# Kernel optimization log

Measured on AMD Instinct MI355X. Metric: run time of the kernel, lower is better.

Reference implementation:

```python
import math
import jax, jax.numpy as jnp
from jax import lax

D_MODEL = 2048
BATCH = 1
SEQ = 16384
DEPTH = 2

ATT_HEADS = 8
ATT_QK_DIM = 64
ATT_V_DIM = 2 * ATT_QK_DIM
ATT_WIDTH = ATT_HEADS * ATT_V_DIM
Q_BLOCK = 128
ROPE_THETA = 500000.0
ROT_DIM = ATT_QK_DIM // 4
POOL_WINDOWS = (2, 4, 8, 16)
N_POOL = len(POOL_WINDOWS)
POOL_CH = 128
POOL_WIDTH = N_POOL * POOL_CH
SSM_GROUP_CH = 16
SSM_WIDTH = 512
SSM_GROUPS = SSM_WIDTH // SSM_GROUP_CH
SSM_STATE = 64
D_FF = 4 * D_MODEL
N_BRANCH = 3
DEEPNORM_ALPHA = (2.0 * DEPTH) ** 0.25
DEEPNORM_BETA = (8.0 * DEPTH) ** -0.25
LN_EPS = 1e-5

Q_COLS = ATT_HEADS * 2 * ATT_QK_DIM
K_COLS = ATT_HEADS * 2 * ATT_QK_DIM
V_COLS = ATT_HEADS * ATT_V_DIM
GATE_COLS = N_BRANCH * D_MODEL
IN_COLS = Q_COLS + K_COLS + V_COLS + POOL_WIDTH + SSM_WIDTH + GATE_COLS
SPLITS = [Q_COLS, Q_COLS + K_COLS, Q_COLS + K_COLS + V_COLS,
          Q_COLS + K_COLS + V_COLS + POOL_WIDTH,
          Q_COLS + K_COLS + V_COLS + POOL_WIDTH + SSM_WIDTH]


def layer_norm(x, g, b):
    xf = x.astype(jnp.float32)
    mu = jnp.mean(xf, axis=-1, keepdims=True)
    var = jnp.mean(jnp.square(xf - mu), axis=-1, keepdims=True)
    return ((xf - mu) * lax.rsqrt(var + LN_EPS)).astype(x.dtype) * g + b


def rotary_tables(positions):
    inv_freq = ROPE_THETA ** (-jnp.arange(0, ROT_DIM, 2, dtype=jnp.float32) / ROT_DIM)
    ang = positions.astype(jnp.float32)[..., None] * inv_freq
    return jnp.cos(ang)[:, :, None, None, :], jnp.sin(ang)[:, :, None, None, :]


def apply_partial_rotary(t, cos, sin):
    half = ROT_DIM // 2
    tr = t[..., :ROT_DIM].astype(jnp.float32)
    t1, t2 = tr[..., :half], tr[..., half:]
    rot = jnp.concatenate([t1 * cos - t2 * sin, t2 * cos + t1 * sin], axis=-1).astype(t.dtype)
    return jnp.concatenate([rot, t[..., ROT_DIM:]], axis=-1)


def diff_attention(q, k, v, lam):
    bsz, s = q.shape[0], q.shape[1]
    nb = s // Q_BLOCK
    scale = 1.0 / math.sqrt(ATT_QK_DIM)
    k1, k2 = k[..., 0, :], k[..., 1, :]
    qb1 = jnp.moveaxis(q[..., 0, :].reshape(bsz, nb, Q_BLOCK, ATT_HEADS, ATT_QK_DIM), 1, 0)
    qb2 = jnp.moveaxis(q[..., 1, :].reshape(bsz, nb, Q_BLOCK, ATT_HEADS, ATT_QK_DIM), 1, 0)
    kpos = jnp.arange(s)
    neg = jnp.finfo(jnp.float32).min

    def block(args):
        i, a1, a2 = args
        qpos = i * Q_BLOCK + jnp.arange(Q_BLOCK)
        mask = (kpos[None, :] <= qpos[:, None])[None, None]
        s1 = jnp.einsum('bqhd,bkhd->bhqk', a1, k1).astype(jnp.float32) * scale
        s2 = jnp.einsum('bqhd,bkhd->bhqk', a2, k2).astype(jnp.float32) * scale
        p1 = jax.nn.softmax(jnp.where(mask, s1, neg), axis=-1)
        p2 = jax.nn.softmax(jnp.where(mask, s2, neg), axis=-1)
        attn = (p1 - lam * p2).astype(v.dtype)
        return jnp.einsum('bhqk,bkhd->bqhd', attn, v)

    out = lax.map(block, (jnp.arange(nb), qb1, qb2))
    return jnp.moveaxis(out, 0, 1).reshape(bsz, s, ATT_HEADS, ATT_V_DIM)


def multiscale_pool(u, w_pool, pool_scale):
    bsz, s, _ = u.shape
    uf = u.astype(jnp.float32).reshape(bsz, s, N_POOL, POOL_CH)
    cs0 = jnp.concatenate([jnp.zeros((bsz, 1, N_POOL, POOL_CH), jnp.float32),
                           jnp.cumsum(uf, axis=1)], axis=1)
    t = jnp.arange(s)
    outs = []
    for g, w in enumerate(POOL_WINDOWS):
        lo = jnp.pad(cs0[:, :, g], ((0, 0), (w - 1, 0), (0, 0)))[:, :s]
        cnt = jnp.minimum(t + 1, w).astype(jnp.float32)[None, :, None]
        outs.append((cs0[:, 1:, g] - lo) / cnt - uf[:, :, g])
    pooled = jnp.stack(outs, axis=2).astype(u.dtype)
    mixed = jnp.einsum('bsgc,gcd->bsgd', pooled, w_pool)
    return mixed.reshape(bsz, s, POOL_WIDTH) * pool_scale


def s5_ssm(u, a_re, a_im, log_dt, b_re, b_im, c_re, c_im, d_skip):
    f32 = jnp.float32
    bsz, s, _ = u.shape
    uf = u.astype(f32).reshape(bsz, s, SSM_GROUPS, SSM_GROUP_CH)
    ar, ai = a_re.astype(f32), a_im.astype(f32)
    dt = jnp.exp(log_dt.astype(f32))[:, None]
    mag = jnp.exp(ar * dt)
    ab_re, ab_im = mag * jnp.cos(ai * dt), mag * jnp.sin(ai * dt)
    den = ar * ar + ai * ai
    nr, ni = ab_re - 1.0, ab_im
    f_re = (nr * ar + ni * ai) / den
    f_im = (ni * ar - nr * ai) / den
    br, bi = b_re.astype(f32), b_im.astype(f32)
    bb_re = f_re[..., None] * br - f_im[..., None] * bi
    bb_im = f_re[..., None] * bi + f_im[..., None] * br
    bu_re = jnp.einsum('bsgh,gph->bsgp', uf, bb_re)
    bu_im = jnp.einsum('bsgh,gph->bsgp', uf, bb_im)
    a_re_t = jnp.broadcast_to(ab_re, bu_re.shape)
    a_im_t = jnp.broadcast_to(ab_im, bu_im.shape)

    def combine(e1, e2):
        a1r, a1i, b1r, b1i = e1
        a2r, a2i, b2r, b2i = e2
        return (a2r * a1r - a2i * a1i, a2r * a1i + a2i * a1r,
                a2r * b1r - a2i * b1i + b2r, a2r * b1i + a2i * b1r + b2i)

    _, _, xr, xi = lax.associative_scan(combine, (a_re_t, a_im_t, bu_re, bu_im), axis=1)
    y = (jnp.einsum('bsgp,ghp->bsgh', xr, c_re.astype(f32))
         - jnp.einsum('bsgp,ghp->bsgh', xi, c_im.astype(f32))
         + d_skip.astype(f32).reshape(SSM_GROUPS, SSM_GROUP_CH) * uf)
    return y.reshape(bsz, s, SSM_WIDTH).astype(u.dtype)


def setup_inputs(seed: int = 0) -> dict:
    key = jax.random.key(seed)
    ks = jax.random.split(key, 32)
    L = DEPTH

    def nrm(k, shape, scale):
        return jax.random.normal(k, shape, jnp.float32) * scale

    n_idx = jnp.arange(SSM_STATE, dtype=jnp.float32)
    return {
        "x": nrm(ks[0], (BATCH, SEQ, D_MODEL), 1.0),
        "positions": jnp.broadcast_to(jnp.arange(SEQ, dtype=jnp.int32)[None, :], (BATCH, SEQ)),
        "ln_in_g": 1.0 + nrm(ks[1], (D_MODEL,), 0.02),
        "ln_in_b": nrm(ks[2], (D_MODEL,), 0.02),
        "w_in": nrm(ks[3], (L, D_MODEL, IN_COLS), D_MODEL ** -0.5),
        "b_gate": nrm(ks[4], (L, GATE_COLS), 0.02),
        "lam_q1": nrm(ks[5], (L, ATT_QK_DIM), 0.1),
        "lam_k1": nrm(ks[6], (L, ATT_QK_DIM), 0.1),
        "lam_q2": nrm(ks[7], (L, ATT_QK_DIM), 0.1),
        "lam_k2": nrm(ks[8], (L, ATT_QK_DIM), 0.1),
        "subln_g": 1.0 + nrm(ks[9], (L, ATT_V_DIM), 0.02),
        "pool_w": nrm(ks[10], (L, N_POOL, POOL_CH, POOL_CH), POOL_CH ** -0.5),
        "pool_scale": 1.0 + nrm(ks[11], (L, POOL_WIDTH), 0.02),
        "ssm_a_re": -0.5 * jnp.exp(nrm(ks[12], (L, SSM_GROUPS, SSM_STATE), 0.01)),
        "ssm_a_im": math.pi * n_idx + nrm(ks[13], (L, SSM_GROUPS, SSM_STATE), 0.01),
        "ssm_log_dt": jax.random.uniform(ks[14], (L, SSM_GROUPS), jnp.float32,
                                         math.log(1e-3), math.log(1e-1)),
        "ssm_b_re": nrm(ks[15], (L, SSM_GROUPS, SSM_STATE, SSM_GROUP_CH), (2.0 * SSM_GROUP_CH) ** -0.5),
        "ssm_b_im": nrm(ks[16], (L, SSM_GROUPS, SSM_STATE, SSM_GROUP_CH), (2.0 * SSM_GROUP_CH) ** -0.5),
        "ssm_c_re": nrm(ks[17], (L, SSM_GROUPS, SSM_GROUP_CH, SSM_STATE), 0.5),
        "ssm_c_im": nrm(ks[18], (L, SSM_GROUPS, SSM_GROUP_CH, SSM_STATE), 0.5),
        "ssm_d": nrm(ks[19], (L, SSM_WIDTH), 1.0),
        "glu_w": nrm(ks[20], (L, SSM_WIDTH, SSM_WIDTH), SSM_WIDTH ** -0.5),
        "glu_b": nrm(ks[21], (L, SSM_WIDTH), 0.02),
        "proj_attn": nrm(ks[22], (L, ATT_WIDTH, D_MODEL), ATT_WIDTH ** -0.5),
        "proj_pool": nrm(ks[23], (L, POOL_WIDTH, D_MODEL), POOL_WIDTH ** -0.5),
        "proj_ssm": nrm(ks[24], (L, SSM_WIDTH, D_MODEL), SSM_WIDTH ** -0.5),
        "w_out": nrm(ks[25], (L, D_MODEL, D_MODEL), DEEPNORM_BETA * D_MODEL ** -0.5),
        "ln1_g": 1.0 + nrm(ks[26], (L, D_MODEL), 0.02),
        "ln1_b": nrm(ks[27], (L, D_MODEL), 0.02),
        "w_up": nrm(ks[28], (L, D_MODEL, D_FF), D_MODEL ** -0.5),
        "w_down": nrm(ks[29], (L, D_FF, D_MODEL), DEEPNORM_BETA * D_FF ** -0.5),
        "ln2_g": 1.0 + nrm(ks[30], (L, D_MODEL), 0.02),
        "ln2_b": nrm(ks[31], (L, D_MODEL), 0.02),
    }


def reference(x, positions, ln_in_g, ln_in_b, w_in, b_gate, lam_q1, lam_k1, lam_q2, lam_k2,
              subln_g, pool_w, pool_scale, ssm_a_re, ssm_a_im, ssm_log_dt, ssm_b_re, ssm_b_im,
              ssm_c_re, ssm_c_im, ssm_d, glu_w, glu_b, proj_attn, proj_pool, proj_ssm, w_out,
              ln1_g, ln1_b, w_up, w_down, ln2_g, ln2_b):
    bsz, s, _ = x.shape
    h = layer_norm(x, ln_in_g, ln_in_b)
    cos, sin = rotary_tables(positions)
    for l in range(DEPTH):
        lam_init = 0.8 - 0.6 * math.exp(-0.3 * l)
        proj = h @ w_in[l]
        q, k, v, u_pool, u_ssm, g = jnp.split(proj, SPLITS, axis=-1)
        gates = jax.nn.sigmoid(g + b_gate[l]).reshape(bsz, s, N_BRANCH, D_MODEL)

        q = apply_partial_rotary(q.reshape(bsz, s, ATT_HEADS, 2, ATT_QK_DIM), cos, sin)
        k = apply_partial_rotary(k.reshape(bsz, s, ATT_HEADS, 2, ATT_QK_DIM), cos, sin)
        v = v.reshape(bsz, s, ATT_HEADS, ATT_V_DIM)
        f32 = jnp.float32
        lam = (jnp.exp(jnp.sum(lam_q1[l].astype(f32) * lam_k1[l].astype(f32)))
               - jnp.exp(jnp.sum(lam_q2[l].astype(f32) * lam_k2[l].astype(f32))) + lam_init)
        o = diff_attention(q, k, v, lam)
        of = o.astype(f32)
        o = (of * lax.rsqrt(jnp.mean(of * of, axis=-1, keepdims=True) + LN_EPS)).astype(x.dtype)
        y_attn = (o * subln_g[l] * (1.0 - lam_init)).reshape(bsz, s, ATT_WIDTH)

        y_pool = multiscale_pool(u_pool, pool_w[l], pool_scale[l])

        y_s = jax.nn.gelu(s5_ssm(u_ssm, ssm_a_re[l], ssm_a_im[l], ssm_log_dt[l], ssm_b_re[l],
                                 ssm_b_im[l], ssm_c_re[l], ssm_c_im[l], ssm_d[l]))
        y_ssm = y_s * jax.nn.sigmoid(y_s @ glu_w[l] + glu_b[l])

        merged = (gates[:, :, 0] * (y_attn @ proj_attn[l])
                  + gates[:, :, 1] * (y_pool @ proj_pool[l])
                  + gates[:, :, 2] * (y_ssm @ proj_ssm[l]))
        h = layer_norm(DEEPNORM_ALPHA * h + merged @ w_out[l], ln1_g[l], ln1_b[l])

        ff = jnp.square(jax.nn.relu(h @ w_up[l])) @ w_down[l]
        h = layer_norm(DEEPNORM_ALPHA * h + ff, ln2_g[l], ln2_b[l])
    return h
```

## Files before the change

### kernel.hip

```cpp
#include <hip/hip_runtime.h>
#include <hip/hip_cooperative_groups.h>
#include <hip/hip_bf16.h>
#include <cstdio>
#include <cstdint>
#include <cmath>
namespace cg = cooperative_groups;
namespace pg8 {
#define PG8_LAS __attribute__((address_space(3)))
typedef unsigned short bf16_t;
typedef short bf16x8 __attribute__((ext_vector_type(8)));
typedef float f32x4 __attribute__((ext_vector_type(4)));
typedef unsigned u32x4 __attribute__((ext_vector_type(4)));
constexpr int BM = 256, BK = 64, HALF = 128, HTB = HALF * BK * 2  , STAGE_BYTES = 8 * HTB, NXCD = 8, WGM = 8;

__host__ __device__ __forceinline__ int lds_byte(int r, int c) { const int st = (r >> 4) * 2 + (c >> 5), rr = r & 15, cc = c & 31, ob = rr * 64 + cc * 2; return st * 1024 + (ob ^ (((ob >> 9) & 1) << 5)); }
__host__ __device__ __forceinline__ void stage_rc(int b, int& R, int& C) { const int st = b / 1024, sb = b % 1024, swz = sb ^ (((sb >> 9) & 1) << 5); R = (st >> 1) * 16 + swz / 64; C = (st & 1) * 32 + (swz % 64) / 2; }
__host__ __device__ __forceinline__ int perm32(int rho) { const int n = rho >> 4, i = rho & 15; return 8 * (i >> 2) + 4 * n + (i & 3); }

struct Unit { int pm, pn; };
struct Gemm { const bf16_t* A; const bf16_t* Bt; int M, N, K; };

struct StaticOrder {
    int nM, nN, nwg, G, c;
    __host__ __device__ void init(int M, int N, int G_, int c_) { nM = M / BM; nN = N / BM; nwg = nM * nN; G = G_; c = c_; }
// ... 515 lines not shown
    GAPB2(o[2]=__builtin_amdgcn_mfma_f32_32x32x16_bf16(PAF(1),VFR(1),o[2],0,0,0), C1,4); \
    GAPB2(o[3]=__builtin_amdgcn_mfma_f32_32x32x16_bf16(PAF(1),VFR(5),o[3],0,0,0), C1,6); \
    GAPB2(o[2]=__builtin_amdgcn_mfma_f32_32x32x16_bf16(PAF(2),VFR(2),o[2],0,0,0), C1,8); \
    GAPB2(o[3]=__builtin_amdgcn_mfma_f32_32x32x16_bf16(PAF(2),VFR(6),o[3],0,0,0), C1,10); \
    GAPB2(o[2]=__builtin_amdgcn_mfma_f32_32x32x16_bf16(PAF(3),VFR(3),o[2],0,0,0), C1,12); \
    GAPB2(o[3]=__builtin_amdgcn_mfma_f32_32x32x16_bf16(PAF(3),VFR(7),o[3],0,0,0), C1,14); \
    }while(0)
  int t=1;
  #undef CMASK
  #define CMASK(P0,P1,t) do{}while(0)
  for(;t+5<NT;t+=2){
    STEP(pB0,pB1,pA0,pA1,t,true,true,true);     WAIT_BAR(3); RESC(); ROT();
    STEP(pA0,pA1,pB0,pB1,t+1,true,true,true);   WAIT_BAR(3); RESC(); ROT();
  }
  #undef CMASK
  #define CMASK(P0,P1,t) do{int jb_=(t)-(NT-4); if(jb_>=0)cmask(P0,P1,jb_,qrel,hi);}while(0)
  #define ENDW(tt) do{ if((tt)+3<NT){WAIT_BAR(3);} else if((tt)+2<NT){WAIT_BAR(2);} else {WAIT_BAR(0);} }while(0)
  for(;t+1<NT;t+=2){
    STEP(pB0,pB1,pA0,pA1,t,(t+3<NT),(t+1<NT),(t+1<NT));       ENDW(t);   RESC(); ROT();
    STEP(pA0,pA1,pB0,pB1,t+1,(t+4<NT),(t+2<NT),(t+2<NT));     ENDW(t+1); RESC(); ROT();
  }
  STEP(pB0,pB1,pA0,pA1,NT-1,false,false,false); RESC();
  { float sacc=pB0[0]+pB0[1]; _Pragma("unroll") for(int r=2;r<16;++r)sacc+=pB0[r]; _Pragma("unroll") for(int r=0;r<16;++r)sacc+=pB1[r]; l_reg+=sacc;
    pw0=(u32x4){PKW(pB0,0),PKW(pB0,2),PKW(pB0,4),PKW(pB0,6)};pw1=(u32x4){PKW(pB0,8),PKW(pB0,10),PKW(pB0,12),PKW(pB0,14)};pw2=(u32x4){PKW(pB1,0),PKW(pB1,2),PKW(pB1,4),PKW(pB1,6)};pw3=(u32x4){PKW(pB1,8),PKW(pB1,10),PKW(pB1,12),PKW(pB1,14)};
    SBAR(); pv(o,vb0+2*sl_cur,PAF(0),PAF(1),PAF(2),PAF(3)); }
  #undef PKW
  #undef PAF
  #undef VFR
  #undef PIN
  #undef MX3
  #undef GAPA
  #undef GAPB
  #undef EX
  #undef VRD
  #undef KRD
  #undef VRD2
  #undef GAPB2
  #undef STEP
  #undef ENDW
  {auto rr=__builtin_amdgcn_permlane32_swap(__float_as_uint(l_reg),__float_as_uint(l_reg),false,false);l_reg=__uint_as_float(rr[0])+__uint_as_float(rr[1]);}
  if(hi==0)wsf[32+r32]=l_reg;asm volatile("s_waitcnt lgkmcnt(0)":::"memory");
  float rli[16];
  #pragma unroll
  for(int r=0;r<16;++r)rli[r]=__builtin_amdgcn_rcpf(wsf[32+crow(r,hi)]);
  bf16*Ow=O+(long)(q0+wid*QBLK)*DM+vcol;
  { bf16*stg=(bf16*)(shm+LDS_OST)+wid*4096;
    #pragma unroll
    for(int r=0;r<16;++r){const int orow=crow(r,hi);
      #pragma unroll
      for(int d0=0;d0<4;++d0)stg[orow*128+d0*32+r32]=__float2bfloat16(o[d0][r]*rli[r]);}
    asm volatile("s_waitcnt lgkmcnt(0)":::"memory");
    #pragma unroll
    for(int i=0;i<8;++i){const int row=i*4+(lane>>4),ch=lane&15; const u32x4 v=*(const u32x4*)(stg+row*128+ch*8); ATTN_STORE16(Ow+(long)row*DM+ch*8,v);} }
  asm volatile("s_waitcnt lgkmcnt(0)\n\ts_barrier":::"memory");
  #undef DMA_K
  #undef DMA_V
  #undef CMASK
  #undef START
  #undef RESC
  #undef ROT
}
constexpr int ATTN_LDS_BYTES=LDS_BYTES;
#undef SBAR
#undef WAIT_BAR
}
constexpr int S = 16384, DMODEL = 2048, DEPTH = 2, INC = 10240, DFF = 8192;
constexpr float LN_EPS = 1e-5f;
constexpr float DN_ALPHA = 1.4142135623730951f;
constexpr int NWAVES = 8, NTHREADS = 512;
constexpr int LDS_BYTES = 147456;
constexpr int NPH = 1 + 10 * DEPTH;
#ifndef MK_ONE_LAUNCH
#define MK_ONE_LAUNCH 1
#endif

typedef unsigned short bf16;
typedef unsigned v4u __attribute__((ext_vector_type(4)));
typedef unsigned v2u __attribute__((ext_vector_type(2)));
typedef float f32x4 __attribute__((ext_vector_type(4)));
#define LAS __attribute__((address_space(3)))

constexpr size_t MiB = 1u << 20;
constexpr size_t WS_WIN = 0, WS_WUP = 40 * MiB, WS_WDN = 72 * MiB, WS_WOUT = 104 * MiB, WS_PCAT = 112 * MiB, WS_GLU = 120 * MiB, WS_PBD = 120 * MiB + 512 * 1024,
                 WS_ROT = 121 * MiB, WS_CS = 122 * MiB, WS_HB = 128 * MiB, WS_Y = 192 * MiB, WS_Q = 288 * MiB, WS_K = 320 * MiB, WS_V = 352 * MiB,
                 WS_UP = 384 * MiB, WS_YS = WS_UP, WS_US = 400 * MiB, WS_POOLED = 416 * MiB, WS_G = 432 * MiB, WS_END = 624 * MiB,
                 WS_MERGED = WS_Q  , WS_HID = 288 * MiB  ;

__device__ __forceinline__ unsigned f2bf(float f) { unsigned u = __builtin_bit_cast(unsigned, f); return (u + 0x7fffu + ((u >> 16) & 1u)) >> 16; }
__device__ __forceinline__ unsigned pk2(float lo, float hi) { return f2bf(lo) | (f2bf(hi) << 16); }
__device__ __forceinline__ float bflo(unsigned w) { return __uint_as_float(w << 16); }
__device__ __forceinline__ float bfhi(unsigned w) { return __uint_as_float(w & 0xffff0000u); }
__device__ __forceinline__ float wave_sum(float v) {
#pragma unroll
    for (int o = 1; o < 64; o <<= 1) v += __shfl_xor(v, o);
    return v;
}

__device__ __forceinline__ void transpose_item(const float* W, int N, bf16* WT, int ldt, int koff, LAS float* scr, int item, int lane) {
    const int nblk = N / 64, kb = item / nblk, nb = item % nblk, k0 = 64 * kb, n0 = 64 * nb;
    const float* src = W + (size_t)k0 * N + n0 + lane;
#pragma unroll
    for (int h = 0; h < 2; ++h) {
        float tmp[32];
#pragma unroll
        for (int i = 0; i < 32; ++i) tmp[i] = src[(size_t)(32 * h + i) * N];
#pragma unroll
        for (int i = 0; i < 32; ++i) scr[(32 * h + i) * 65 + lane] = tmp[i];
    }
    asm volatile("s_waitcnt lgkmcnt(0)" ::: "memory");
    const int c = lane & 7;
#pragma unroll
    for (int j = 0; j < 8; ++j) { const int n = (lane >> 3) + 8 * j; const LAS float* s = scr + (8 * c) * 65 + n;
        v4u o; o.x = pk2(s[0 * 65], s[1 * 65]); o.y = pk2(s[2 * 65], s[3 * 65]); o.z = pk2(s[4 * 65], s[5 * 65]); o.w = pk2(s[6 * 65], s[7 * 65]);
        *(v4u*)(WT + (size_t)(n0 + n) * ldt + koff + k0 + 8 * c) = o; }
    asm volatile("s_waitcnt lgkmcnt(0)" ::: "memory");
}

struct Args { const void* in[33]; float* out; unsigned char* ws; int ph_lo, ph_hi; };

__device__ __forceinline__ void convert_weights(const Args& A, int l, LAS unsigned char* lds, int gw, int NGW, int wave, int lane, int gtid, int NT) {
    unsigned char* ws = A.ws;
    LAS float* scr = (LAS float*)(lds + wave * 16640);
    const float* w_in = (const float*)A.in[4] + (size_t)l * DMODEL * INC;
    const float* w_up = (const float*)A.in[29] + (size_t)l * DMODEL * DFF;
    const float* w_dn = (const float*)A.in[30] + (size_t)l * DFF * DMODEL;
    const float* w_out = (const float*)A.in[26] + (size_t)l * DMODEL * DMODEL;
    const float* p_at = (const float*)A.in[23] + (size_t)l * 1024 * DMODEL;
    const float* p_po = (const float*)A.in[24] + (size_t)l * 512 * DMODEL;
    const float* p_ss = (const float*)A.in[25] + (size_t)l * 512 * DMODEL;
    const float* glu = (const float*)A.in[21] + (size_t)l * 512 * 512;
    const float* pool_w = (const float*)A.in[11] + (size_t)l * 4 * 128 * 128;
    constexpr int I_IN = 32 * 160, I_UP = 32 * 128, I_DN = 128 * 32, I_OUT = 32 * 32, I_PA = 16 * 32, I_PP = 8 * 32, I_PS = 8 * 32, I_GL = 8 * 8;
    constexpr int NITEMS = I_IN + I_UP + I_DN + I_OUT + I_PA + I_PP + I_PS + I_GL;
    for (int it = gw; it < NITEMS; it += NGW) {
        int r = it;
        if (r < I_IN) { transpose_item(w_in, INC, (bf16*)(ws + WS_WIN), DMODEL, 0, scr, r, lane); continue; } r -= I_IN;
        if (r < I_UP) { transpose_item(w_up, DFF, (bf16*)(ws + WS_WUP), DMODEL, 0, scr, r, lane); continue; } r -= I_UP;
        if (r < I_DN) { transpose_item(w_dn, DMODEL, (bf16*)(ws + WS_WDN), DFF, 0, scr, r, lane); continue; } r -= I_DN;
        if (r < I_OUT) { transpose_item(w_out, DMODEL, (bf16*)(ws + WS_WOUT), DMODEL, 0, scr, r, lane); continue; } r -= I_OUT;
        if (r < I_PA) { transpose_item(p_at, DMODEL, (bf16*)(ws + WS_PCAT), DMODEL, 0, scr, r, lane); continue; } r -= I_PA;
        if (r < I_PP) { transpose_item(p_po, DMODEL, (bf16*)(ws + WS_PCAT), DMODEL, 1024, scr, r, lane); continue; } r -= I_PP;
        if (r < I_PS) { transpose_item(p_ss, DMODEL, (bf16*)(ws + WS_PCAT), DMODEL, 1536, scr, r, lane); continue; } r -= I_PS;
        transpose_item(glu, 512, (bf16*)(ws + WS_GLU), 512, 0, scr, r, lane);
    }
    bf16* pbd = (bf16*)(ws + WS_PBD);
    for (int idx = gtid; idx < 512 * 512; idx += NT) { const int n = idx >> 9, k = idx & 511; const int g = n >> 7;
        const float v = (g == (k >> 7)) ? pool_w[((size_t)g * 128 + (k & 127)) * 128 + (n & 127)] : 0.f; pbd[idx] = (bf16)f2bf(v); }
}

__device__ __forceinline__ void ln_rows_in(const float* src, const float* gam, const float* bet, bf16* dstb, int gw, int NGW, int lane) {
    for (int m = gw; m < S; m += NGW) {
        const f32x4* xr = (const f32x4*)(src + (size_t)m * DMODEL) + lane;
        f32x4 v[8]; float s = 0.f;
#pragma unroll
        for (int j = 0; j < 8; ++j) { v[j] = xr[64 * j]; s += (v[j].x + v[j].y) + (v[j].z + v[j].w); }
        const float mean = wave_sum(s) * (1.f / DMODEL); float s2 = 0.f;
#pragma unroll
        for (int j = 0; j < 8; ++j) { v[j] = v[j] - mean; s2 += (v[j].x * v[j].x + v[j].y * v[j].y) + (v[j].z * v[j].z + v[j].w * v[j].w); }
        const float rstd = 1.f / sqrtf(wave_sum(s2) * (1.f / DMODEL) + LN_EPS);
        v2u* ob = (v2u*)(dstb + (size_t)m * DMODEL) + lane;
#pragma unroll
        for (int j = 0; j < 8; ++j) { const f32x4 gg = ((const f32x4*)gam)[lane + 64 * j], bb = ((const f32x4*)bet)[lane + 64 * j];
            const f32x4 o = v[j] * rstd * gg + bb; v2u w; w.x = pk2(o.x, o.y); w.y = pk2(o.z, o.w); ob[64 * j] = w; }
    }
}
template <bool FINAL>
__device__ __forceinline__ void ln_rows_bf(bf16* hb, const float* gam, const float* bet, float* outf, int gw, int NGW, int lane) {
// ... 141 lines not shown
                for (int mm = 0; mm < 4; ++mm) { const bf16x8s xf = *(const LAS bf16x8s*)(Xs + j16 * 136 + mm * 32 + q4 * 8); y4 = __builtin_amdgcn_mfma_f32_16x16x32_bf16(xf, Cf[mm], y4, 0, 0, 0); }
                asm volatile("s_waitcnt lgkmcnt(0)" ::: "memory");
#pragma unroll
                for (int r = 0; r < 4; ++r) {
                    const size_t off = (size_t)(t0 + 4 * q4 + r) * 512 + g * 16 + j16;
                    const float uval = __uint_as_float((unsigned)US[off] << 16);
                    const float y = y4[r] + dsk * uval;
                    const float ys = 0.5f * y * (1.0f + tanhf(0.7978845608028654f * (y + 0.044715f * y * y * y)));
                    YS[off] = (bf16)f2bf(ys);
                }
            }
        }
        if (!PASSB) ((f32x2*)CS)[(size_t)(sc * 32 + g) * 64 + lane] = (f32x2){xr, xi};
    }
}

template <bool PASSB>
__device__ __forceinline__ void ssm_pass_old(const SsmP P, const bf16* US, float* CS, bf16* YS, int gw, int NGW, int lane) {
    typedef float f32x2 __attribute__((ext_vector_type(2)));
    for (int it = gw; it < 64 * 32; it += NGW) {
        const int g = it & 31, sc = it >> 5, gp = g * 64 + lane;
        const float are = P.a_re[gp], aim = P.a_im[gp], dt = expf(P.log_dt[g]);
        const float mag = expf(are * dt); float sn, cs; sincosf(aim * dt, &sn, &cs);
        const float abr = mag * cs, abi = mag * sn;
        const float den = are * are + aim * aim, nr0 = abr - 1.0f, ni0 = abi;
        const float fre = (nr0 * are + ni0 * aim) / den, fim = (ni0 * are - nr0 * aim) / den;
        float Bre[16], Bim[16];
#pragma unroll
        for (int q = 0; q < 4; ++q) { const f32x4 r = ((const f32x4*)(P.b_re + (size_t)gp * 16))[q], i = ((const f32x4*)(P.b_im + (size_t)gp * 16))[q];
#pragma unroll
            for (int k = 0; k < 4; ++k) { Bre[4 * q + k] = fre * r[k] - fim * i[k]; Bim[4 * q + k] = fre * i[k] + fim * r[k]; } }
        float xr = 0.f, xi = 0.f;
        float Cre[16], Cim[16]; float dsk = 0.f;
        if (PASSB) {
            float aLr = abr, aLi = abi;
#pragma unroll
            for (int q = 0; q < 8; ++q) { const float n_ = aLr * aLr - aLi * aLi; aLi = 2.0f * aLr * aLi; aLr = n_; }
            const f32x2* csp = (const f32x2*)CS + g * 64 + lane;
#pragma unroll 4
            for (int cc = 0; cc < sc; ++cc) { const f32x2 s = csp[(size_t)cc * 2048]; const float n_ = aLr * xr - aLi * xi + s.x; xi = aLr * xi + aLi * xr + s.y; xr = n_; }
#pragma unroll
            for (int h = 0; h < 16; ++h) { Cre[h] = P.c_re[(size_t)(g * 16 + h) * 64 + lane]; Cim[h] = P.c_im[(size_t)(g * 16 + h) * 64 + lane]; }
            dsk = P.d[g * 16 + (lane & 15)];
        }
#define SSM_STEP(j) do { float bur = 0.f, bui = 0.f; \
            _Pragma("unroll") for (int d_ = 0; d_ < 8; ++d_) { const unsigned w_ = (unsigned)__builtin_amdgcn_readlane((int)ur[d_], (j)); const float lo_ = bflo(w_), hi_ = bfhi(w_); \
                bur += Bre[2 * d_] * lo_ + Bre[2 * d_ + 1] * hi_; bui += Bim[2 * d_] * lo_ + Bim[2 * d_ + 1] * hi_; } \
            const float nr_ = abr * xr - abi * xi + bur; xi = abr * xi + abi * xr + bui; xr = nr_; } while (0)
        const v4u* up = (const v4u*)(US + (size_t)(sc * 256 + lane) * 512 + g * 16);
        v4u ua = up[0], ub = up[1];
#pragma unroll 1
        for (int ck = 0; ck < 4; ++ck) {
            const int t0 = sc * 256 + ck * 64;
            const unsigned ur[8] = {ua.x, ua.y, ua.z, ua.w, ub.x, ub.y, ub.z, ub.w};
            if (ck < 3) { ua = up[(size_t)(ck + 1) * 64 * 64]; ub = up[(size_t)(ck + 1) * 64 * 64 + 1]; }
            if (!PASSB) {
                for (int j = 0; j < 64; ++j) SSM_STEP(j);
            } else {
                const int tk = lane >> 4, hh = lane & 15;
                for (int jj = 0; jj < 16; ++jj) {
                    float v[64];
#pragma unroll
                    for (int k = 0; k < 4; ++k) { SSM_STEP(4 * jj + k);
#pragma unroll
                        for (int h = 0; h < 16; ++h) v[k * 16 + h] = Cre[h] * xr - Cim[h] * xi; }
#pragma unroll
                    for (int s = 0; s < 6; ++s) { const int m = 32 >> s; const bool hi_half = (lane & m) != 0;
#pragma unroll
                        for (int i = 0; i < m; ++i) { const float snd = hi_half ? v[i] : v[i + m]; const float kp = hi_half ? v[i + m] : v[i]; v[i] = kp + __shfl_xor(snd, m); } }
                    const size_t off = (size_t)(t0 + 4 * jj + tk) * 512 + g * 16 + hh;
                    const float uval = __uint_as_float((unsigned)US[off] << 16);
                    const float y = v[0] + dsk * uval;
                    const float ys = 0.5f * y * (1.0f + tanhf(0.7978845608028654f * (y + 0.044715f * y * y * y)));
                    YS[off] = (bf16)f2bf(ys);
                }
            }
        }
        if (!PASSB) ((f32x2*)CS)[(size_t)(sc * 32 + g) * 64 + lane] = (f32x2){xr, xi};
#undef SSM_STEP
    }
}


#define WSP(T, off) ((T*)(args.ws + (off)))
__device__ __forceinline__ SsmP ssm_params(const Args& args, int l) {
    return SsmP{(const float*)args.in[13] + l * 2048, (const float*)args.in[14] + l * 2048, (const float*)args.in[15] + l * 32, (const float*)args.in[16] + (size_t)l * 32768,
                (const float*)args.in[17] + (size_t)l * 32768, (const float*)args.in[18] + (size_t)l * 32768, (const float*)args.in[19] + (size_t)l * 32768, (const float*)args.in[20] + l * 512};
}
__global__ void __launch_bounds__(NTHREADS, 2) fwd_kernel(Args args) {
    extern __shared__ __attribute__((aligned(16))) unsigned char lds_raw[];
    LAS unsigned char* lds = (LAS unsigned char*)lds_raw;
    const int lo = args.ph_lo, hi = args.ph_hi;
#define IN(k) (lo <= (k) && (k) < hi)
#define SEAM(k) do { if ((k) + 1 < hi) cg::this_grid().sync(); } while (0)
#define IDS() int tid = threadIdx.x; asm volatile("" : "+v"(tid)); const int lane = tid & 63, wave = __builtin_amdgcn_readfirstlane(tid >> 6); const int G = gridDim.x, bx = blockIdx.x, vcu = (G % 8 == 0) ? (bx % 8) * (G / 8) + bx / 8 : bx; \
              const int gw = vcu * NWAVES + wave, NGW = G * NWAVES, gtid = bx * NTHREADS + tid, NT = G * NTHREADS; (void)gw; (void)NGW; (void)gtid; (void)NT; (void)lane; (void)wave; (void)vcu;

    if (IN(0)) {
        IDS();
        const int* pos = (const int*)args.in[1]; float* ROT = WSP(float, WS_ROT);
        for (int idx = gtid; idx < S * 8; idx += NT) { const int t = idx >> 3, i = idx & 7;
            const float inv = powf(500000.0f, -(float)(2 * i) / 16.0f), ang = (float)pos[t] * inv;
            ROT[t * 16 + i] = cosf(ang); ROT[t * 16 + 8 + i] = sinf(ang); }
        ln_rows_in((const float*)args.in[0], (const float*)args.in[2], (const float*)args.in[3], WSP(bf16, WS_HB), gw, NGW, lane);
        convert_weights(args, 0, lds, gw, NGW, wave, lane, gtid, NT);
        SEAM(0);
    }
#pragma unroll 1
    for (int l = 0; l < DEPTH; ++l) {
        const int pb = 1 + 10 * l;
        if (IN(pb + 0)) {
            const int G = gridDim.x, bx = blockIdx.x;
            pg8::Gemm g{WSP(bf16, WS_HB), WSP(const bf16, WS_WIN), S, INC, DMODEL}; pg8::StaticOrder So; So.init(S, INC, G, bx);
            pg8::EpiInProj E{WSP(bf16, WS_Q), WSP(bf16, WS_K), WSP(bf16, WS_V), WSP(bf16, WS_UP), WSP(bf16, WS_US), WSP(bf16, WS_G), (const float*)args.in[5] + (size_t)l * 6144, WSP(float, WS_ROT)};
            pg8::gemm_phase<pg8::EpiInProj, pg8::StaticOrder, pg8::NoHook, true, true>(lds, g, So, E, pg8::NoHook{});
            SEAM(pb + 0);
        }
        if (IN(pb + 1)) {
            { IDS();
              ssm_pass_old<false>(ssm_params(args, l), WSP(bf16, WS_US), WSP(float, WS_CS), WSP(bf16, WS_YS), gw, NGW, lane);
              pool_means(WSP(bf16, WS_UP), WSP(bf16, WS_POOLED), gtid, NT); }
            __syncthreads();
            const int G = gridDim.x, bx = blockIdx.x, vcu = (G % 8 == 0) ? (bx % 8) * (G / 8) + bx / 8 : bx;
            for (int u = vcu; u < 1024; u += G) {
                const int i = u >> 8, v = u & 255, vh = v >> 4, s = v & 15, qb = 16 * i + ((i & 1) ? 15 - s : s);
                const int head = vh >> 1, comp = vh & 1, qcol = head * 128 + comp * 64, vcol = head * 128;
                attn_body::attn_unit<8>(qcol, vcol, qb, WSP(const attn_body::bf16, WS_Q), WSP(const attn_body::bf16, WS_K), WSP(const attn_body::bf16, WS_V),
                                        (attn_body::bf16*)args.out + (comp ? (size_t)S * 1024 : 0), (char*)lds_raw);
            }
            SEAM(pb + 1);
        }
        if (IN(pb + 2)) {
            IDS();
            ssm_pass<true>(ssm_params(args, l), WSP(bf16, WS_US), WSP(float, WS_CS), WSP(bf16, WS_YS), lds + wave * SSM_WAVE_LDS, gw, NGW, lane);
            const float lam_init = 0.8f - 0.6f * expf(-0.3f * (float)l);
            const float p1 = ((const float*)args.in[6])[l * 64 + lane] * ((const float*)args.in[7])[l * 64 + lane], p2 = ((const float*)args.in[8])[l * 64 + lane] * ((const float*)args.in[9])[l * 64 + lane];
            const float lam = expf(wave_sum(p1)) - expf(wave_sum(p2)) + lam_init;
            attn_combine(WSP(bf16, WS_Y), (const bf16*)args.out, (const bf16*)args.out + (size_t)S * 1024, (const float*)args.in[10] + l * 128, lam, lam_init, gw, NGW, lane);
            SEAM(pb + 2);
        }
        if (IN(pb + 3)) {
            const int G = gridDim.x, bx = blockIdx.x;
            {
                pg8::Gemm g{WSP(bf16, WS_YS), WSP(const bf16, WS_GLU), S, 512, 512}; pg8::StaticOrder So; So.init(S, 512, G, bx);
                pg8::EpiGen<1> E{WSP(bf16, WS_Y) + 1536, 2048, (const float*)args.in[22] + l * 512, WSP(bf16, WS_YS), 512};
                pg8::gemm_phase<pg8::EpiGen<1>, pg8::StaticOrder, pg8::NoHook, true, true>(lds, g, So, E, pg8::NoHook{});
            }
            {
                pg8::Gemm g{WSP(bf16, WS_POOLED), WSP(const bf16, WS_PBD), S, 512, 512}; pg8::StaticOrder So; So.init(S, 512, G, (bx + G / 2) % G);
                pg8::EpiGen<0> E{WSP(bf16, WS_Y) + 1024, 2048, (const float*)args.in[12] + l * 512, nullptr, 0};
                pg8::gemm_phase<pg8::EpiGen<0>, pg8::StaticOrder, pg8::NoHook, true, true>(lds, g, So, E, pg8::NoHook{});
            }
            SEAM(pb + 3);
        }
        if (IN(pb + 4)) {
            const int G = gridDim.x, bx = blockIdx.x;
            pg8::Gemm g{WSP(bf16, WS_Y), WSP(const bf16, WS_PCAT), S, DMODEL, DMODEL}; pg8::StaticOrder So; So.init(S, DMODEL, G, bx);
            pg8::EpiGen<2> E{WSP(bf16, WS_MERGED), 2048, nullptr, WSP(bf16, WS_G) + 4096, 6144};
            pg8::gemm_phase<pg8::EpiGen<2>, pg8::StaticOrder, pg8::HookMerged, true, true>(lds, g, So, E, pg8::HookMerged{WSP(bf16, WS_G)});
            SEAM(pb + 4);
        }
        if (IN(pb + 5)) {
            const int G = gridDim.x, bx = blockIdx.x;
            pg8::Gemm g{WSP(bf16, WS_MERGED), WSP(const bf16, WS_WOUT), S, DMODEL, DMODEL}; pg8::StaticOrder So; So.init(S, DMODEL, G, bx);
            pg8::EpiResid E{WSP(bf16, WS_HB), DMODEL, DN_ALPHA};
            pg8::gemm_phase<pg8::EpiResid, pg8::StaticOrder, pg8::NoHook, true, true>(lds, g, So, E, pg8::NoHook{});
            SEAM(pb + 5);
        }
        if (IN(pb + 6)) {
            IDS();
            ln_rows_bf<false>(WSP(bf16, WS_HB), (const float*)args.in[27] + l * DMODEL, (const float*)args.in[28] + l * DMODEL, nullptr, gw, NGW, lane);
            SEAM(pb + 6);
        }
        if (IN(pb + 7)) {
            const int G = gridDim.x, bx = blockIdx.x;
            pg8::Gemm g{WSP(bf16, WS_HB), WSP(const bf16, WS_WUP), S, DFF, DMODEL}; pg8::StaticOrder So; So.init(S, DFF, G, bx);
            pg8::EpiGen<3> E{WSP(bf16, WS_HID), DFF, nullptr, nullptr, 0};
            pg8::gemm_phase<pg8::EpiGen<3>, pg8::StaticOrder, pg8::NoHook, true, true>(lds, g, So, E, pg8::NoHook{});
            SEAM(pb + 7);
        }
        if (IN(pb + 8)) {
            const int G = gridDim.x, bx = blockIdx.x;
            pg8::Gemm g{WSP(bf16, WS_HID), WSP(const bf16, WS_WDN), S, DMODEL, DFF}; pg8::StaticOrder So; So.init(S, DMODEL, G, bx);
            pg8::EpiResid E{WSP(bf16, WS_HB), DMODEL, DN_ALPHA};
            pg8::gemm_phase<pg8::EpiResid, pg8::StaticOrder, pg8::NoHook, true, true>(lds, g, So, E, pg8::NoHook{});
            SEAM(pb + 8);
        }
        if (IN(pb + 9)) {
            IDS();
            if (l + 1 < DEPTH) ln_rows_bf<false>(WSP(bf16, WS_HB), (const float*)args.in[31] + l * DMODEL, (const float*)args.in[32] + l * DMODEL, nullptr, gw, NGW, lane);
            else ln_rows_bf<true>(WSP(bf16, WS_HB), (const float*)args.in[31] + l * DMODEL, (const float*)args.in[32] + l * DMODEL, args.out, gw, NGW, lane);
            if (l + 1 < DEPTH) convert_weights(args, l + 1, lds, gw, NGW, wave, lane, gtid, NT);
            SEAM(pb + 9);
        }
    }
#undef IN
#undef SEAM
#undef IDS
}

extern "C" void kernel_launch(void* const* d_in, const int* in_sizes, int n_in, void* d_out, int out_size, void* d_ws, size_t ws_size, hipStream_t stream) {
    static int grid = 0;
    if (grid == 0) {
        if (n_in != 33 || out_size != S * DMODEL || ws_size < WS_END) { fprintf(stderr, "kernel_launch: unexpected problem (n_in %d, out %d, ws %zu < %zu)\n", n_in, out_size, ws_size, (size_t)WS_END); grid = -1; return; }
        int dev = 0, cus = 0, per_cu = 0;
        hipGetDevice(&dev); hipDeviceGetAttribute(&cus, hipDeviceAttributeMultiprocessorCount, dev);
        hipFuncSetAttribute((const void*)fwd_kernel, hipFuncAttributeMaxDynamicSharedMemorySize, LDS_BYTES);
        hipOccupancyMaxActiveBlocksPerMultiprocessor(&per_cu, (const void*)fwd_kernel, NTHREADS, LDS_BYTES);
        (void)hipGetLastError();
        if (per_cu < 1) { fprintf(stderr, "kernel_launch: occupancy query returned %d\n", per_cu); per_cu = 1; }
        grid = cus;
        if (grid > 256) grid = 256;
    }
    if (grid < 0) return;
    Args a{};
    for (int i = 0; i < 33; ++i) a.in[i] = d_in[i];
    a.out = (float*)d_out; a.ws = (unsigned char*)d_ws;
#if MK_ONE_LAUNCH
    a.ph_lo = 0; a.ph_hi = NPH;
    void* kargs[] = {&a};
    hipError_t e = hipLaunchCooperativeKernel((const void*)fwd_kernel, dim3(grid), dim3(NTHREADS), kargs, LDS_BYTES, stream);
    if (e != hipSuccess) fprintf(stderr, "cooperative launch failed: %s (grid %d)\n", hipGetErrorString(e), grid);
#else
    for (int ph = 0; ph < NPH; ++ph) { a.ph_lo = ph; a.ph_hi = ph + 1; hipLaunchKernelGGL(fwd_kernel, dim3(grid), dim3(NTHREADS), LDS_BYTES, stream, a); }
#endif
}
```

Measured before the change: 6.325 ms.

## Replace grid sync with hierarchical per-XCD barrier and remap attention units

Replaces the cooperative-groups grid sync between phases (except the first seam) with a two-level barrier: blocks first arrive on a per-XCD counter, then one representative per XCD arrives on a top-level counter, with spin timeouts as a safety net. This aims to cut the cost of the many grid-wide barriers by keeping most atomic traffic local to each XCD. It also remaps the attention work units so each XCD handles a contiguous set of query blocks for a head/component pair, which should improve K/V locality in each XCD's L2. The barrier state lives in workspace and is zeroed by a memset before each launch, and the timeout paths could silently break ordering if they trigger.

```diff
diff --git a/kernel.hip b/kernel.hip
--- a/kernel.hip
+++ b/kernel.hip
@@ -621,7 +621,7 @@
 
 constexpr size_t MiB = 1u << 20;
 constexpr size_t WS_WIN = 0, WS_WUP = 40 * MiB, WS_WDN = 72 * MiB, WS_WOUT = 104 * MiB, WS_PCAT = 112 * MiB, WS_GLU = 120 * MiB, WS_PBD = 120 * MiB + 512 * 1024,
-                 WS_ROT = 121 * MiB, WS_CS = 122 * MiB, WS_HB = 128 * MiB, WS_Y = 192 * MiB, WS_Q = 288 * MiB, WS_K = 320 * MiB, WS_V = 352 * MiB,
+                 WS_ROT = 121 * MiB, WS_CS = 122 * MiB, WS_BAR = 126 * MiB  , WS_HB = 128 * MiB, WS_Y = 192 * MiB, WS_Q = 288 * MiB, WS_K = 320 * MiB, WS_V = 352 * MiB,
                  WS_UP = 384 * MiB, WS_YS = WS_UP, WS_US = 400 * MiB, WS_POOLED = 416 * MiB, WS_G = 432 * MiB, WS_END = 624 * MiB,
                  WS_MERGED = WS_Q  , WS_HID = 288 * MiB  ;
 
@@ -929,6 +929,74 @@
 }
 
 
+#define XB_TMO      128
+#define XB_XCNT(j)  (256  + 64 * (j))
+#define XB_XSUB(j)  (1280 + 64 * (j))
+#define XB_XGEN(j)  (2304 + 64 * (j))
+#define XB_TOP      3328
+#define XB_TOPGEN   3392
+#define XCD_BAR_WORDS 3456
+#define XB_SPIN_CAP (1u << 18)
+
+__device__ __forceinline__ unsigned xb_ld(unsigned* p)              { return __hip_atomic_load(p, __ATOMIC_RELAXED, __HIP_MEMORY_SCOPE_AGENT); }
+__device__ __forceinline__ unsigned xb_add(unsigned* p, unsigned v) { return __hip_atomic_fetch_add(p, v, __ATOMIC_RELAXED, __HIP_MEMORY_SCOPE_AGENT); }
+__device__ __forceinline__ unsigned xb_xcc_id() { return (unsigned)__builtin_amdgcn_s_getreg((3 << 11) | 20) & 0xFu; }
+#define XB_SPIN(cond, bar) do { unsigned _sp = 0; while (cond) { __builtin_amdgcn_s_sleep(1); \
+    if ((++_sp & 255u) == 0u) { if (xb_ld(&(bar)[XB_TMO])) break; if (_sp > XB_SPIN_CAP) { atomicAdd(&(bar)[XB_TMO], 1u); break; } } } } while (0)
+
+struct XcdBarrier {
+    unsigned* bar; unsigned x;
+    volatile LAS unsigned* st;
+};
+
+__device__ __forceinline__ XcdBarrier xcd_barrier_post(unsigned* bar, volatile LAS unsigned* st) {
+    XcdBarrier b; b.bar = bar; b.x = xb_xcc_id(); b.st = st;
+    if (threadIdx.x == 0) (void)xb_add(&bar[XB_XCNT(b.x)], 1u);
+    return b;
+}
+__device__ __forceinline__ void xcd_barrier_complete(unsigned* bar, unsigned x, unsigned& nloc, unsigned& nx) {
+    const unsigned G = gridDim.x * gridDim.y * gridDim.z;
+    unsigned sum, cnt, mine, sp = 0u;
+    for (;;) {
+        sum = 0u; cnt = 0u; mine = 0u;
+#pragma unroll
+        for (unsigned j = 0; j < 16; ++j) { const unsigned c = xb_ld(&bar[XB_XCNT(j)]); sum += c; cnt += (c > 0u) ? 1u : 0u; mine = (j == x) ? c : mine; }
+        if (sum == G) break;
+        __builtin_amdgcn_s_sleep(1);
+        if ((++sp & 255u) == 0u) { if (xb_ld(&bar[XB_TMO])) break; if (sp > XB_SPIN_CAP) { atomicAdd(&bar[XB_TMO], 1u); break; } }
+    }
+    nloc = mine > 0u ? mine : 1u; nx = cnt > 0u ? cnt : 1u;
+}
+
+__device__ __forceinline__ void xcd_barrier(const XcdBarrier& b) {
+    asm volatile("s_waitcnt vmcnt(0)" ::: "memory");
+    __syncthreads();
+    if (threadIdx.x == 0) {
+        unsigned* bar = b.bar;
+        __builtin_amdgcn_s_waitcnt(0);
+        unsigned nloc = b.st[0], nx = b.st[1];
+        if (nloc == 0u) { xcd_barrier_complete(bar, b.x, nloc, nx); b.st[0] = nloc; b.st[1] = nx; }
+        const unsigned old = xb_add(&bar[XB_XSUB(b.x)], 1u);
+        const unsigned gen = old / nloc;
+        if (old + 1u == (gen + 1u) * nloc) {
+            __builtin_amdgcn_fence(__ATOMIC_RELEASE, "agent");
+            asm volatile("s_waitcnt vmcnt(0)" ::: "memory");
+            const unsigned og = xb_add(&bar[XB_TOP], 1u);
+            const unsigned tg = og / nx;
+            if (og + 1u == (tg + 1u) * nx) xb_add(&bar[XB_TOPGEN], 1u);
+            else XB_SPIN(xb_ld(&bar[XB_TOPGEN]) == tg, bar);
+            __builtin_amdgcn_fence(__ATOMIC_ACQUIRE, "agent");
+            xb_add(&bar[XB_XGEN(b.x)], 1u);
+            asm volatile("s_waitcnt vmcnt(0)" ::: "memory");
+        } else {
+            XB_SPIN(xb_ld(&bar[XB_XGEN(b.x)]) == gen, bar);
+            __builtin_amdgcn_fence(__ATOMIC_ACQUIRE, "agent");
+            asm volatile("s_waitcnt vmcnt(0)" ::: "memory");
+        }
+    }
+    __syncthreads();
+}
+
 #define WSP(T, off) ((T*)(args.ws + (off)))
 __device__ __forceinline__ SsmP ssm_params(const Args& args, int l) {
     return SsmP{(const float*)args.in[13] + l * 2048, (const float*)args.in[14] + l * 2048, (const float*)args.in[15] + l * 32, (const float*)args.in[16] + (size_t)l * 32768,
@@ -938,8 +1006,13 @@
     extern __shared__ __attribute__((aligned(16))) unsigned char lds_raw[];
     LAS unsigned char* lds = (LAS unsigned char*)lds_raw;
     const int lo = args.ph_lo, hi = args.ph_hi;
+    volatile LAS unsigned* xst = (volatile LAS unsigned*)(lds + LDS_BYTES - 64);
+    if (threadIdx.x < 2) xst[threadIdx.x] = 0u;
+    __syncthreads();
+    XcdBarrier xbar; xbar.bar = (unsigned*)(args.ws + WS_BAR); xbar.x = 0; xbar.st = nullptr;
+    if (hi - lo > 1) xbar = xcd_barrier_post((unsigned*)(args.ws + WS_BAR), xst);
 #define IN(k) (lo <= (k) && (k) < hi)
-#define SEAM(k) do { if ((k) + 1 < hi) cg::this_grid().sync(); } while (0)
+#define SEAM(k) do { if ((k) + 1 < hi) { if ((k) == 0) cg::this_grid().sync(); else xcd_barrier(xbar); } } while (0)
 #define IDS() int tid = threadIdx.x; asm volatile("" : "+v"(tid)); const int lane = tid & 63, wave = __builtin_amdgcn_readfirstlane(tid >> 6); const int G = gridDim.x, bx = blockIdx.x, vcu = (G % 8 == 0) ? (bx % 8) * (G / 8) + bx / 8 : bx; \
               const int gw = vcu * NWAVES + wave, NGW = G * NWAVES, gtid = bx * NTHREADS + tid, NT = G * NTHREADS; (void)gw; (void)NGW; (void)gtid; (void)NT; (void)lane; (void)wave; (void)vcu;
 
@@ -970,7 +1043,7 @@
             __syncthreads();
             const int G = gridDim.x, bx = blockIdx.x, vcu = (G % 8 == 0) ? (bx % 8) * (G / 8) + bx / 8 : bx;
             for (int u = vcu; u < 1024; u += G) {
-                const int i = u >> 8, v = u & 255, vh = v >> 4, s = v & 15, qb = 16 * i + ((i & 1) ? 15 - s : s);
+                const int i = u >> 8, v = u & 255, xc = v >> 5, c = v & 31, vh = 2 * xc + (i >> 1), qb = (i & 1) ? 63 - c : c;
                 const int head = vh >> 1, comp = vh & 1, qcol = head * 128 + comp * 64, vcol = head * 128;
                 attn_body::attn_unit<8>(qcol, vcol, qb, WSP(const attn_body::bf16, WS_Q), WSP(const attn_body::bf16, WS_K), WSP(const attn_body::bf16, WS_V),
                                         (attn_body::bf16*)args.out + (comp ? (size_t)S * 1024 : 0), (char*)lds_raw);
@@ -1064,6 +1137,7 @@
     for (int i = 0; i < 33; ++i) a.in[i] = d_in[i];
     a.out = (float*)d_out; a.ws = (unsigned char*)d_ws;
 #if MK_ONE_LAUNCH
+    (void)hipMemsetAsync((unsigned char*)d_ws + WS_BAR, 0, XCD_BAR_WORDS * 4, stream);
     a.ph_lo = 0; a.ph_hi = NPH;
     void* kargs[] = {&a};
     hipError_t e = hipLaunchCooperativeKernel((const void*)fwd_kernel, dim3(grid), dim3(NTHREADS), kargs, LDS_BYTES, stream);
```

Result: faster. 6.095 ms (-3.6%).
